# Optimization experiments

Hardware: AMD Instinct MI355X
Metric: run time of the kernel (lower is better)

## Reference

```python
import math
import jax, jax.numpy as jnp
from jax import lax
import numpy as np

D_MODEL = 1024
BATCH = 32
SEQ = 2048
DEPTH = 4

GRID_W = 64
CTX_LEN = 256
N_EVEN = (DEPTH + 1) // 2
N_ODD = DEPTH // 2
D_FF = 4 * D_MODEL
Q_BLOCK = 128
ROPE_THETA = 10000.0
RMS_EPS = 1e-6
N_MOD = 6

HEAD_DIM = 64
DIFF_QK_DIM = HEAD_DIM
DIFF_V_DIM = 2 * HEAD_DIM
DIFF_HEADS = (D_MODEL // 2) // DIFF_V_DIM
DIFF_SCALE = DIFF_QK_DIM ** -0.5
GQA_DIM = HEAD_DIM
GQA_Q_HEADS = (D_MODEL // 2) // GQA_DIM
GQA_KV_HEADS = 2
GQA_GROUP = GQA_Q_HEADS // GQA_KV_HEADS
GQA_SCALE = GQA_DIM ** -0.5
AB_SPLITS = (DIFF_HEADS * 2 * DIFF_QK_DIM, DIFF_HEADS * 2 * DIFF_QK_DIM, DIFF_HEADS * DIFF_V_DIM,
             GQA_Q_HEADS * GQA_DIM, GQA_KV_HEADS * GQA_DIM, GQA_KV_HEADS * GQA_DIM)
AB_IN_W = sum(AB_SPLITS)
AB_OUT_W = DIFF_HEADS * DIFF_V_DIM + GQA_Q_HEADS * GQA_DIM
MLA_NOPE = 64
MLA_ROPE = 32
MLA_QK_DIM = MLA_NOPE + MLA_ROPE
MLA_V = 64
MLA_HEADS = D_MODEL // MLA_V
MLA_Q_RANK = D_MODEL // 2
MLA_KV_RANK = D_MODEL // 4
MLA_SPLITS = (MLA_Q_RANK, MLA_KV_RANK, MLA_ROPE)
MLA_IN_W = sum(MLA_SPLITS)
MLA_OUT_W = MLA_HEADS * MLA_V
MLA_SCALE = MLA_QK_DIM ** -0.5


def rmsnorm(x, g):
    xf = x.astype(jnp.float32)
    y = xf * lax.rsqrt(jnp.mean(xf * xf, axis=-1, keepdims=True) + RMS_EPS)
    return (y * g.astype(jnp.float32)).astype(x.dtype)


def modulate(h, shift, scale):
    return h * (1 + scale) + shift


def lambda_init(layer):
    return 0.8 - 0.6 * math.exp(-0.3 * layer)


def split_cols(t, widths):
    idx = np.cumsum(widths)[:-1].tolist()
    return jnp.split(t, idx, axis=-1)


def axial_rope(n_tokens, rot_dim):
    rows = n_tokens // GRID_W
    n_freq = rot_dim // 4
    inv_freq = ROPE_THETA ** (-jnp.arange(n_freq, dtype=jnp.float32) / n_freq)
    row = jnp.repeat(jnp.arange(rows, dtype=jnp.float32), GRID_W)
    col = jnp.tile(jnp.arange(GRID_W, dtype=jnp.float32), rows)
    ang = jnp.concatenate([row[:, None] * inv_freq, col[:, None] * inv_freq], axis=-1)
    return jnp.cos(ang), jnp.sin(ang)


def apply_rope(x, cos, sin):
    half = x.shape[-1] // 2
    x1, x2 = x[..., :half], x[..., half:]
    cos, sin = cos.astype(x.dtype), sin.astype(x.dtype)
    return jnp.concatenate([x1 * cos - x2 * sin, x2 * cos + x1 * sin], axis=-1)


def blockwise(fn, q):
    *lead, n_q, d = q.shape
    nb = n_q // Q_BLOCK
    qb = jnp.moveaxis(q.reshape(*lead, nb, Q_BLOCK, d), -3, 0)
    ob = jnp.moveaxis(lax.map(fn, qb), 0, -3)
    return ob.reshape(*ob.shape[:-3], n_q, ob.shape[-1])


def gqa_attend(q, k, v, scale):
    s = jnp.einsum('bhgqd,bhkd->bhgqk', q, k).astype(jnp.float32) * scale
    p = jax.nn.softmax(s, axis=-1).astype(v.dtype)
    return jnp.einsum('bhgqk,bhkd->bhgqd', p, v)


def diff_attend(q, k, v, lam):
    s = jnp.einsum('bhmqd,bhmkd->bhmqk', q, k).astype(jnp.float32) * DIFF_SCALE
    p = jax.nn.softmax(s, axis=-1)
    a = (p[:, :, 0] - lam * p[:, :, 1]).astype(v.dtype)
    return jnp.einsum('bhqk,bhkd->bhqd', a, v)


def prefix_attention(attend, q_lat, k_lat, v_lat, q_ctx, k_ctx, v_ctx, compute_ctx):
    k_all = jnp.concatenate([k_ctx, k_lat], axis=-2)
    v_all = jnp.concatenate([v_ctx, v_lat], axis=-2)
    out_lat = blockwise(lambda qb: attend(qb, k_all, v_all), q_lat)
    out_ctx = attend(q_ctx, k_ctx, v_ctx) if compute_ctx else None
    return out_lat, out_ctx


def diff_gqa_mixer(h_lat, h_ctx, rope, w_in, w_out, diff_qk_norm, diff_lambda, diff_subln,
                   gqa_qk_norm, lam_init, compute_ctx):
    def project(h, rope_cs):
        b, n, _ = h.shape
        aq, ak, av, bq, bk, bv = split_cols(h @ w_in, AB_SPLITS)
        aq = rmsnorm(aq.reshape(b, n, DIFF_HEADS, 2, DIFF_QK_DIM).transpose(0, 2, 3, 1, 4), diff_qk_norm[0])
        ak = rmsnorm(ak.reshape(b, n, DIFF_HEADS, 2, DIFF_QK_DIM).transpose(0, 2, 3, 1, 4), diff_qk_norm[1])
        av = av.reshape(b, n, DIFF_HEADS, DIFF_V_DIM).transpose(0, 2, 1, 3)
        bq = rmsnorm(bq.reshape(b, n, GQA_KV_HEADS, GQA_GROUP, GQA_DIM).transpose(0, 2, 3, 1, 4), gqa_qk_norm[0])
        bk = rmsnorm(bk.reshape(b, n, GQA_KV_HEADS, GQA_DIM).transpose(0, 2, 1, 3), gqa_qk_norm[1])
        bv = bv.reshape(b, n, GQA_KV_HEADS, GQA_DIM).transpose(0, 2, 1, 3)
        if rope_cs is not None:
            cos, sin = rope_cs
            aq, ak, bq, bk = (apply_rope(t, cos, sin) for t in (aq, ak, bq, bk))
        return aq, ak, av, bq, bk, bv

    aq, ak, av, bq, bk, bv = project(h_lat, rope)
    caq, cak, cav, cbq, cbk, cbv = project(h_ctx, None)
    lq1, lk1, lq2, lk2 = diff_lambda.astype(jnp.float32)
    lam = jnp.exp(jnp.sum(lq1 * lk1)) - jnp.exp(jnp.sum(lq2 * lk2)) + lam_init
    a_lat, a_ctx = prefix_attention(lambda q, k, v: diff_attend(q, k, v, lam),
                                    aq, ak, av, caq, cak, cav, compute_ctx)
    b_lat, b_ctx = prefix_attention(lambda q, k, v: gqa_attend(q, k, v, GQA_SCALE),
                                    bq, bk, bv, cbq, cbk, cbv, compute_ctx)

    def merge(a, bo):
        bsz, _, n, _ = a.shape
        a = (rmsnorm(a, diff_subln) * (1.0 - lam_init)).transpose(0, 2, 1, 3).reshape(bsz, n, DIFF_HEADS * DIFF_V_DIM)
        bo = bo.transpose(0, 3, 1, 2, 4).reshape(bsz, n, GQA_Q_HEADS * GQA_DIM)
        return jnp.concatenate([a, bo], axis=-1) @ w_out

    y_ctx = merge(a_ctx, b_ctx) if compute_ctx else None
    return merge(a_lat, b_lat), y_ctx


def mla_mixer(h_lat, h_ctx, rope, w_in, q_norm, w_q_up, kv_norm, w_kv_up, qk_norm, w_out, compute_ctx):
    def project(h, rope_cs):
        b, n, _ = h.shape
        q_c, kv_c, k_r = split_cols(h @ w_in, MLA_SPLITS)
        q = (rmsnorm(q_c, q_norm) @ w_q_up).reshape(b, n, MLA_HEADS, MLA_QK_DIM).transpose(0, 2, 1, 3)
        kv = (rmsnorm(kv_c, kv_norm) @ w_kv_up).reshape(b, n, MLA_HEADS, MLA_NOPE + MLA_V).transpose(0, 2, 1, 3)
        k_nope, v = kv[..., :MLA_NOPE], kv[..., MLA_NOPE:]
        k_rope = jnp.broadcast_to(k_r[:, None], (b, MLA_HEADS, n, MLA_ROPE))
        k = jnp.concatenate([k_nope, k_rope], axis=-1)
        q = rmsnorm(q, qk_norm[0])
        k = rmsnorm(k, qk_norm[1])
        if rope_cs is not None:
            cos, sin = rope_cs
            q = jnp.concatenate([q[..., :MLA_NOPE], apply_rope(q[..., MLA_NOPE:], cos, sin)], axis=-1)
            k = jnp.concatenate([k[..., :MLA_NOPE], apply_rope(k[..., MLA_NOPE:], cos, sin)], axis=-1)
        return q[:, :, None], k, v

    q, k, v = project(h_lat, rope)
    cq, ck, cv = project(h_ctx, None)
    o_lat, o_ctx = prefix_attention(lambda qq, kk, vv: gqa_attend(qq, kk, vv, MLA_SCALE),
                                    q, k, v, cq, ck, cv, compute_ctx)

    def out(o):
        bsz, _, _, n, _ = o.shape
        return o[:, :, 0].transpose(0, 2, 1, 3).reshape(bsz, n, MLA_OUT_W) @ w_out

    y_ctx = out(o_ctx) if compute_ctx else None
    return out(o_lat), y_ctx


def sqrelu_mlp(h, w1, w2):
    return jnp.square(jax.nn.relu(h @ w1)) @ w2


def setup_inputs(seed: int = 0) -> dict:
    key = jax.random.key(seed)
    ks = jax.random.split(key, 23)
    f32 = jnp.float32

    def w(k, shape, fan_in, gain=1.0):
        return jax.random.normal(k, shape, f32) * (gain * fan_in ** -0.5)

    def g(k, shape):
        return 1.0 + 0.02 * jax.random.normal(k, shape, f32)

    return {
        'x': jax.random.normal(ks[0], (BATCH, SEQ, D_MODEL), f32),
        'c': jax.random.normal(ks[1], (BATCH, D_MODEL), f32),
        'ctx': jax.random.normal(ks[2], (BATCH, CTX_LEN, D_MODEL), f32),
        'c_ctx': jax.random.normal(ks[3], (D_MODEL,), f32),
        'ada_w': w(ks[4], (DEPTH, D_MODEL, N_MOD * D_MODEL), D_MODEL, 0.5),
        'ada_b': 0.02 * jax.random.normal(ks[5], (DEPTH, N_MOD * D_MODEL), f32),
        'norm_mix': g(ks[6], (DEPTH, D_MODEL)),
        'norm_mlp': g(ks[7], (DEPTH, D_MODEL)),
        'mlp_w1': w(ks[8], (DEPTH, D_MODEL, D_FF), D_MODEL),
        'mlp_w2': w(ks[9], (DEPTH, D_FF, D_MODEL), D_FF),
        'ab_w_in': w(ks[10], (N_EVEN, D_MODEL, AB_IN_W), D_MODEL),
        'ab_w_out': w(ks[11], (N_EVEN, AB_OUT_W, D_MODEL), AB_OUT_W),
        'diff_qk_norm': g(ks[12], (N_EVEN, 2, DIFF_QK_DIM)),
        'diff_lambda': 0.1 * jax.random.normal(ks[13], (N_EVEN, 4, DIFF_QK_DIM), f32),
        'diff_subln': g(ks[14], (N_EVEN, DIFF_V_DIM)),
        'gqa_qk_norm': g(ks[15], (N_EVEN, 2, GQA_DIM)),
        'mla_w_in': w(ks[16], (N_ODD, D_MODEL, MLA_IN_W), D_MODEL),
        'mla_q_norm': g(ks[17], (N_ODD, MLA_Q_RANK)),
        'mla_w_q_up': w(ks[18], (N_ODD, MLA_Q_RANK, MLA_HEADS * MLA_QK_DIM), MLA_Q_RANK),
        'mla_kv_norm': g(ks[19], (N_ODD, MLA_KV_RANK)),
        'mla_w_kv_up': w(ks[20], (N_ODD, MLA_KV_RANK, MLA_HEADS * (MLA_NOPE + MLA_V)), MLA_KV_RANK),
        'mla_qk_norm': g(ks[21], (N_ODD, 2, MLA_QK_DIM)),
        'mla_w_out': w(ks[22], (N_ODD, MLA_OUT_W, D_MODEL), MLA_OUT_W),
    }


def reference(x, c, ctx, c_ctx, ada_w, ada_b, norm_mix, norm_mlp, mlp_w1, mlp_w2,
              ab_w_in, ab_w_out, diff_qk_norm, diff_lambda, diff_subln, gqa_qk_norm,
              mla_w_in, mla_q_norm, mla_w_q_up, mla_kv_norm, mla_w_kv_up, mla_qk_norm, mla_w_out):
    n_lat = x.shape[1]
    rope_hd = axial_rope(n_lat, HEAD_DIM)
# ... rest of the reference not shown
```

## Files before the change

kernel.hip:

```cpp
#include <hip/hip_runtime.h>
#include <hip/hip_cooperative_groups.h>
#include <cstdio>
#include <cstdint>
#include <cmath>
namespace cg = cooperative_groups;
__device__ __forceinline__ int fresh_lane() { int m1 = -1; asm volatile("" : "+s"(m1)); return __builtin_amdgcn_mbcnt_hi(m1, __builtin_amdgcn_mbcnt_lo(m1, 0)); }
namespace pg8 {
#define PG8_LAS __attribute__((address_space(3)))
typedef unsigned short bf16_t;
typedef short bf16x8 __attribute__((ext_vector_type(8)));
typedef float f32x4 __attribute__((ext_vector_type(4)));
typedef unsigned u32x4 __attribute__((ext_vector_type(4)));
constexpr int BM = 256, BK = 64, HALF = 128, HTB = HALF * BK * 2  , STAGE_BYTES = 8 * HTB, NXCD = 8, WGM = 8;

__host__ __device__ __forceinline__ int lds_byte(int r, int c) { const int st = (r >> 4) * 2 + (c >> 5), rr = r & 15, cc = c & 31, ob = rr * 64 + cc * 2; return st * 1024 + (ob ^ (((ob >> 9) & 1) << 5)); }
__host__ __device__ __forceinline__ void stage_rc(int b, int& R, int& C) { const int st = b / 1024, sb = b % 1024, swz = sb ^ (((sb >> 9) & 1) << 5); R = (st >> 1) * 16 + swz / 64; C = (st & 1) * 32 + (swz % 64) / 2; }
__host__ __device__ __forceinline__ int perm32(int rho) { const int n = rho >> 4, i = rho & 15; return 8 * (i >> 2) + 4 * n + (i & 3); }

struct Unit { int pm, pn; };
struct Gemm { const bf16_t* A; const bf16_t* Bt; int M, N, K; };

struct StaticOrder {
    int nM, nN, nwg, G, c;
    __host__ __device__ void init(int M, int N, int G_, int c_) { nM = M / BM; nN = N / BM; nwg = nM * nN; G = G_; c = c_; }
    __host__ __device__ bool next(int i, Unit& u) const {
        const long L = (long)i * G + c; if (L >= nwg) return false;
        int wgid = (int)L; { const int q = nwg / NXCD, r = nwg % NXCD, xcd = wgid % NXCD, off = wgid / NXCD; wgid = (xcd < r ? xcd * (q + 1) : r * (q + 1) + (xcd - r) * q) + off; }
        const int nig = WGM * nN, gid = wgid / nig, fm = gid * WGM, gsz = (nM - fm) < WGM ? (nM - fm) : WGM;
        u.pm = fm + ((wgid % nig) % gsz); u.pn = (wgid % nig) / gsz; return true;
    }
    __device__ __forceinline__ void a_ready(const Unit&) const {}
    __device__ __forceinline__ void done(const Unit&) const {}
};

__device__ __forceinline__ unsigned cvt_pk_bf16(float lo, float hi) { unsigned r; asm volatile("v_cvt_pk_bf16_f32 %0, %1, %2" : "=v"(r) : "v"(lo), "v"(hi)); return r; }
typedef float f32x2 __attribute__((ext_vector_type(2)));
typedef unsigned u32x2 __attribute__((ext_vector_type(2)));
__device__ __forceinline__ float rinv_of(float ssq, float invn) { return 1.0f / sqrtf(ssq * invn + 1e-6f); }
__device__ __forceinline__ int mi_of_tile(int r0) { return r0 < 65536 ? (r0 >> 11) : 32; }
template <int ACT, int HEADMAP, bool NORM> struct EpiStore {
    static constexpr bool PERM = true, AFTER_DRAIN = false, HEAD64 = false;
    bf16_t* O; int ldc; const float* ssq; const float* shw; int ldshw; float invn;
    __device__ __forceinline__ void operator()(const f32x4 (&acc)[2][2][4][2], const Unit& u, int wr, int wc, int fr, int fq) const {
        { const int t_ = fresh_lane(); fr = t_ & 15; fq = (t_ >> 4) & 3; }
        const int row0 = u.pm * BM + wr * 64 + fr; const int colb = u.pn * BM + wc * 32 + 8 * fq;
        f32x4 sw[2][2];
        if (NORM) { const float* sp = shw + (size_t)mi_of_tile(u.pm * BM) * ldshw + colb;
#pragma unroll
            for (int bj = 0; bj < 2; ++bj) { sw[bj][0] = *(const f32x4*)(sp + bj * HALF); sw[bj][1] = *(const f32x4*)(sp + bj * HALF + 4); } }
        float riv[2][4];
#pragma unroll
        for (int ai = 0; ai < 2; ++ai)
#pragma unroll
            for (int m = 0; m < 4; ++m) riv[ai][m] = NORM ? ssq[row0 + ai * HALF + m * 16] : 0.f;
#pragma unroll
        for (int ai = 0; ai < 2; ++ai)
#pragma unroll
            for (int m = 0; m < 4; ++m) { const int row = row0 + ai * HALF + m * 16; bf16_t* rowp = O + (size_t)row * ldc;
                float ri = 1.0f; if (NORM) ri = rinv_of(riv[ai][m], invn);
#pragma unroll
                for (int bj = 0; bj < 2; ++bj) { const int c = colb + bj * HALF; const int dc = HEADMAP ? ((c >> 6) * 96 + (c & 63)) : c;
                    f32x4 v0 = acc[ai][bj][m][0], v1 = acc[ai][bj][m][1];
                    if (NORM) { v0 = v0 * ri + sw[bj][0]; v1 = v1 * ri + sw[bj][1]; }
                    if (ACT == 1) {
#pragma unroll
                        for (int e = 0; e < 4; ++e) { float a = v0[e] > 0.f ? v0[e] : 0.f; v0[e] = a * a; float b = v1[e] > 0.f ? v1[e] : 0.f; v1[e] = b * b; } }
                    u32x4 w; w.x = cvt_pk_bf16(v0[0], v0[1]); w.y = cvt_pk_bf16(v0[2], v0[3]); w.z = cvt_pk_bf16(v1[0], v1[1]); w.w = cvt_pk_bf16(v1[2], v1[3]);
                    *(u32x4*)(rowp + dc) = w; } }
    }
};
template <bool NORM> struct EpiVT {
    static constexpr bool PERM = true, AFTER_DRAIN = false, HEAD64 = false;
    bf16_t* VT; int NF; const float* ssq; const float* shw; int ldshw; float invn;
    __device__ __forceinline__ void operator()(const f32x4 (&acc)[2][2][4][2], const Unit& u, int wr, int wc, int fr, int fq) const {
        { const int t_ = fresh_lane(); fr = t_ & 15; fq = (t_ >> 4) & 3; }
        const int r0 = u.pn * BM; int b, kv0; if (r0 < 65536) { b = r0 >> 11; kv0 = 256 + (r0 & 2047); } else { b = (r0 - 65536) >> 8; kv0 = 0; }
        const int f0 = u.pm * BM + wr * 64 + fr;
        f32x4 ri[2][2];
        if (NORM) {
#pragma unroll
            for (int bj = 0; bj < 2; ++bj)
#pragma unroll
                for (int n = 0; n < 2; ++n) { const f32x4 s = *(const f32x4*)(ssq + r0 + bj * HALF + wc * 32 + 8 * fq + 4 * n); ri[bj][n] = (f32x4){rinv_of(s.x, invn), rinv_of(s.y, invn), rinv_of(s.z, invn), rinv_of(s.w, invn)}; } }
        const float* sp = NORM ? shw + (size_t)mi_of_tile(r0) * ldshw : nullptr;
        float shv[2][4];
#pragma unroll
        for (int ai = 0; ai < 2; ++ai)
#pragma unroll
            for (int m = 0; m < 4; ++m) shv[ai][m] = NORM ? sp[f0 + ai * HALF + m * 16] : 0.f;
#pragma unroll
        for (int ai = 0; ai < 2; ++ai)
#pragma unroll
            for (int m = 0; m < 4; ++m) { const int f = f0 + ai * HALF + m * 16; bf16_t* rowp = VT + ((size_t)b * NF + f) * 2304 + kv0;
                const float sh = shv[ai][m];
#pragma unroll
                for (int bj = 0; bj < 2; ++bj) { const int cw = bj * HALF + wc * 32 + 8 * fq; const int gb = cw & ~15, o = cw & 15;
#pragma unroll
                    for (int n = 0; n < 2; ++n) { const int o4 = o + 4 * n; const int pos = (o4 & 3) | (((o4 >> 2) & 1) << 3) | (((o4 >> 3) & 1) << 2);
                        f32x4 v = acc[ai][bj][m][n]; if (NORM) v = v * ri[bj][n] + sh;
                        u32x2 w; w.x = cvt_pk_bf16(v[0], v[1]); w.y = cvt_pk_bf16(v[2], v[3]);
                        *(u32x2*)(rowp + gb + pos) = w; } } }
    }
};
struct EpiMlaIn {
    static constexpr bool PERM = true, AFTER_DRAIN = false, HEAD64 = false;
    const float* ssq; const float* shw; bf16_t* QCg; bf16_t* KVCg; bf16_t* KR; const float* gq; const float* gkv; float* ssq_q; float* ssq_kv;
    __device__ __forceinline__ void operator()(const f32x4 (&acc)[2][2][4][2], const Unit& u, int wr, int wc, int fr, int fq) const {
        const int ln_ = fresh_lane(); fr = ln_ & 15; fq = (ln_ >> 4) & 3;
        const int row0 = u.pm * BM + wr * 64 + fr; const int colb = u.pn * BM + wc * 32 + 8 * fq;
        const float* sp = shw + (size_t)mi_of_tile(u.pm * BM) * 1024 + colb;
// ... 805 lines not shown
__device__ __forceinline__ int ticket_publish(unsigned v, bool mine, volatile LAS unsigned* slot) {
    if (mine) *slot = v;
    __syncthreads();
    const unsigned r = *slot;
    __syncthreads();
    return __builtin_amdgcn_readfirstlane((int)r);
}
struct Args { const float* in[23]; float* out; unsigned char* ws; };

__global__ void __launch_bounds__(NTHR, 2) mega_fwd(Args args) {
    extern __shared__ __attribute__((aligned(16))) unsigned char lds_raw[];
    LAS unsigned char* lds = (LAS unsigned char*)lds_raw;
    cg::grid_group grid = cg::this_grid();
    const int wave_s = __builtin_amdgcn_readfirstlane(threadIdx.x >> 6);
    if (threadIdx.x < 16) ((LAS unsigned*)(lds + MISC_OFF))[threadIdx.x] = 0u;
    __syncthreads();
    const XcdBarrier xbar = xcd_barrier_post((unsigned*)(args.ws + WS_CTL), (volatile LAS unsigned*)(lds + MISC_OFF));
    const int G = gridDim.x, bx = blockIdx.x; const int vcu = (G % 8 == 0) ? (bx % 8) * (G / 8) + bx / 8 : bx;
    const int NGW = G * NWAVES;
    unsigned char* ws = args.ws;
    const float* x_in = args.in[0]; const float* c_in = args.in[1]; const float* ctx_in = args.in[2]; const float* cctx_in = args.in[3];
    const float* ada_w = args.in[4]; const float* ada_b = args.in[5]; const float* norm_mix = args.in[6]; const float* norm_mlp = args.in[7];
    float* MOD = (float*)(ws + WS_MOD); float* XCTX = (float*)(ws + WS_XCTX); bf16* H = (bf16*)(ws + WS_H); unsigned char* RG = ws + WS_R;
    float* XLAT = args.out;

    {   const int tid = threadIdx.x, lane = tid & 63, wave = __builtin_amdgcn_readfirstlane(tid >> 6);
        const bool split = G >= 96; const int NGW = split ? (G - 48) * NWAVES : G * NWAVES; const int gw = split ? ((bx >= 48) ? (bx - 48) * NWAVES + wave : NGW + wave) : bx * NWAVES + wave;
        if (bx < 48) {
            LAS float* S = (LAS float*)lds;
            for (int idx = tid; idx < 33 * 1024; idx += NTHR) { const int b = idx >> 10, k = idx & 1023; const float cv = (b < 32) ? c_in[b * 1024 + k] : cctx_in[k]; S[idx] = cv / (1.0f + __expf(-cv)); }
            __syncthreads();
            for (int item = bx; item < 48; item += G) {
                const int L = item / 12, col = (item % 12) * 512 + wave * 64 + lane; const float* wp = ada_w + (size_t)L * 1024 * 6144 + col;
                float acc[33];
#pragma unroll
                for (int b = 0; b < 33; ++b) acc[b] = 0.f;
                float wn[16];
#pragma unroll
                for (int e = 0; e < 16; ++e) wn[e] = wp[(size_t)e * 6144];
                for (int kb = 0; kb < 1024; kb += 16) {
                    float wc[16];
#pragma unroll
                    for (int e = 0; e < 16; ++e) wc[e] = wn[e];
                    if (kb + 16 < 1024) {
#pragma unroll
                        for (int e = 0; e < 16; ++e) wn[e] = wp[(size_t)(kb + 16 + e) * 6144]; }
#pragma unroll
                    for (int q4 = 0; q4 < 4; ++q4)
#pragma unroll
                        for (int b = 0; b < 33; ++b) { const f32x4 s = *(const LAS f32x4*)(S + b * 1024 + kb + 4 * q4); acc[b] += (s.x * wc[4 * q4] + s.y * wc[4 * q4 + 1]) + (s.z * wc[4 * q4 + 2] + s.w * wc[4 * q4 + 3]); }
                }
                const float bias = ada_b[L * 6144 + col];
#pragma unroll
                for (int b = 0; b < 33; ++b) MOD[((size_t)L * 33 + b) * 6144 + col] = acc[b] + bias;
            }
            __syncthreads();
        }
        LAS float* scr = (LAS float*)(lds + wave * 16384); int cur = 0;
        if (gw < NGW) {
        for (int i2 = 0; i2 < 2; ++i2) {
            unsigned char* we = ws + WS_W + (size_t)i2 * 8 * MiB; bf16* WinM = (bf16*)we; bf16* WinV = (bf16*)(we + 3584 * 1024); bf16* Wout = (bf16*)(we + 5 * MiB);
            const float* win = args.in[10] + (size_t)i2 * 1024 * 2304;
            xpose_seg(win, 1024, 2304, 0, 1024, false, WinM, 0, scr, gw, NGW, cur, lane);
            xpose_seg(win, 1024, 2304, 1536, 640, false, WinM, 1024, scr, gw, NGW, cur, lane);
            xpose_seg(win, 1024, 2304, 1024, 512, false, WinV, 0, scr, gw, NGW, cur, lane);
            xpose_seg(win, 1024, 2304, 2176, 128, false, WinV, 512, scr, gw, NGW, cur, lane);
            zero_rows(WinM, 1024, 1664, 128, gw, NGW, lane); zero_rows(WinV, 1024, 640, 128, gw, NGW, lane);
            xpose_seg(args.in[11] + (size_t)i2 * 1024 * 1024, 1024, 1024, 0, 1024, false, Wout, 0, scr, gw, NGW, cur, lane);
            unsigned char* wo = ws + WS_W + 16 * MiB + (size_t)i2 * 8 * MiB; bf16* MWin = (bf16*)wo; bf16* MQup = (bf16*)(wo + 2 * MiB); bf16* MKn = (bf16*)(wo + 3584 * 1024); bf16* MV = (bf16*)(wo + 4 * MiB); bf16* MWout = (bf16*)(wo + 4608 * 1024);
            xpose_seg(args.in[16] + (size_t)i2 * 1024 * 800, 1024, 800, 0, 800, false, MWin, 0, scr, gw, NGW, cur, lane);
            zero_rows(MWin, 1024, 800, 224, gw, NGW, lane);
            xpose_seg(args.in[18] + (size_t)i2 * 512 * 1536, 512, 1536, 0, 1536, false, MQup, 0, scr, gw, NGW, cur, lane);
            xpose_seg(args.in[20] + (size_t)i2 * 256 * 2048, 256, 2048, 0, 1024, true, MKn, 0, scr, gw, NGW, cur, lane);
            xpose_seg(args.in[20] + (size_t)i2 * 256 * 2048, 256, 2048, 64, 1024, true, MV, 0, scr, gw, NGW, cur, lane);
            xpose_seg(args.in[22] + (size_t)i2 * 1024 * 1024, 1024, 1024, 0, 1024, false, MWout, 0, scr, gw, NGW, cur, lane);
        }
        for (int L = 0; L < 4; ++L) {
            unsigned char* wm = ws + WS_W + 32 * MiB + (size_t)L * 16 * MiB;
            xpose_seg(args.in[8] + (size_t)L * 1024 * 4096, 1024, 4096, 0, 4096, false, (bf16*)wm, 0, scr, gw, NGW, cur, lane);
            xpose_seg(args.in[9] + (size_t)L * 4096 * 1024, 4096, 1024, 0, 1024, false, (bf16*)(wm + 8 * MiB), 0, scr, gw, NGW, cur, lane);
        }
        }
    }
    grid.sync();
    {
        float* MOD = (float*)(ws + WS_MOD); bf16* SHB = (bf16*)(ws + WS_SHB); float* SSQ1 = (float*)(ws + WS_SSQ); float* SSQ2 = SSQ1 + 131072;
        const int lane = fresh_lane(); const int gw = vcu * NWAVES + wave_s;
        for (int idx = gw; idx < 264; idx += NGW) { const int L = idx / 66, rem = idx % 66, w = rem / 33, b = rem % 33;
            const float* src = MOD + ((size_t)L * 33 + b) * 6144 + (w ? 3072 : 0); bf16* dst = SHB + ((size_t)(2 * L + w) * 256 + b) * 1024;
#pragma unroll
            for (int j = 0; j < 4; ++j) { const f32x4 v = *(const f32x4*)(src + 256 * j + 4 * lane); u32x2 o; o.x = pk2(v.x, v.y); o.y = pk2(v.z, v.w); *(u32x2*)(dst + 256 * j + 4 * lane) = o; } }
        prep_phase(x_in, ctx_in, norm_mix, MOD, 1024, (bf16*)(ws + WS_H), SSQ1, vcu, NGW, wave_s);
        zero_f32(SSQ2, R, vcu, NGW, wave_s);
        zero_f32((float*)(ws + WS_SSQM), 262144, vcu, NGW, wave_s);
    }
    xcd_barrier(xbar, wave_s);
    {
        pg8::Gemm g{(const bf16*)(ws + WS_SHB), (const bf16*)(ws + WS_W), 2048, 256, 1024}; pg8::ShwOrder S{G, bx}; pg8::EpiShw E{(float*)(ws + WS_SHW)};
        pg8::gemm_phase<pg8::EpiShw, pg8::ShwOrder, true, true>(lds, g, S, E, wave_s);
    }
    xcd_barrier(xbar, wave_s);

    const int G0 = G, bx0 = bx, vcu0 = vcu;
    for (int L = 0; L < 4; ++L) {
        int G = G0, bx = bx0, vcu = vcu0; asm volatile("" : "+s"(G), "+s"(bx), "+s"(vcu)); const int NGW = G * NWAVES;
        const __attribute__((address_space(4))) Args* ap = (const __attribute__((address_space(4))) Args*)__builtin_amdgcn_kernarg_segment_ptr(); asm volatile("" : "+s"(ap));
        unsigned char* ws = ap->ws; float* XLAT = ap->out; const float* x_in = ap->in[0]; const float* ctx_in = ap->in[2]; const float* norm_mix = ap->in[6]; const float* norm_mlp = ap->in[7];
        float* MOD = (float*)(ws + WS_MOD); float* XCTX = (float*)(ws + WS_XCTX); bf16* H = (bf16*)(ws + WS_H); unsigned char* RG = ws + WS_R;
        const int i2 = L >> 1; const bool last = (L == 3);
        const float* modl = MOD + (size_t)L * 33 * 6144;
        const float* xl = (L == 0) ? x_in : XLAT; const float* xc = (L == 0) ? ctx_in : XCTX;
        float* SSQ1 = (float*)(ws + WS_SSQ); float* SSQ2 = SSQ1 + 131072; const float* SHWin = (const float*)(ws + WS_SHW) + (size_t)L * 33 * 8192; const float* SHW1 = SHWin + 33 * 4096;
        const int Ln = (L < 3) ? L + 1 : 3;
        bf16* ATT;
        if ((L & 1) == 0) {
            unsigned char* we = ws + WS_W + (size_t)i2 * 8 * MiB; const bf16* WinM = (const bf16*)we; const bf16* WinV = (const bf16*)(we + 3584 * 1024); const bf16* Wout = (const bf16*)(we + 5 * MiB);
            bf16* RAW = (bf16*)RG; bf16* VT = (bf16*)(RG + 252 * MiB); ATT = (bf16*)(RG + 576 * MiB);
            {   pg8::Gemm g{H, WinM, R, 1792, 1024}; pg8::StaticOrder S; S.init(R, 1792, G, bx); pg8::EpiEvenIn E{RAW, SSQ1, SHWin, ap->in[12] + i2 * 128 + 64, ap->in[15] + i2 * 128 + 64};
                pg8::gemm_phase<pg8::EpiEvenIn, pg8::StaticOrder, true, true>(lds, g, S, E, wave_s); }
            {   pg8::Gemm g{WinV, H, 768, R, 1024}; pg8::StaticOrder S; S.init(768, R, G, bx); pg8::EpiVT<true> E{VT, 768, SSQ1, SHWin + 1792, 2560, 1.0f / 1024.0f};
                pg8::gemm_phase<pg8::EpiVT<true>, pg8::StaticOrder, true, true>(lds, g, S, E, wave_s); }
            xcd_barrier(xbar, wave_s);
            {
                const int lane = fresh_lane(), wave = wave_s;
                const float* lamp = ap->in[13] + i2 * 256;
                const float lam_init = 0.8f - 0.6f * __expf(-0.3f * (float)L);
                const float lam_v = __expf(wave_sum(lamp[lane] * lamp[64 + lane], lane)) - __expf(wave_sum(lamp[128 + lane] * lamp[192 + lane], lane)) + lam_init;
                const float lam = __builtin_bit_cast(float, __builtin_amdgcn_readfirstlane(__builtin_bit_cast(int, lam_v)));
                const float* subln = ap->in[14] + i2 * 128;
                const int nlat_d = 1024, nctx_d = 128, nlat_g = 2048, nctx_g = 256;
#ifndef NO_DIFF
                unsigned* ctrs = (unsigned*)(ws + WS_CTL) + 3584 + 8 * L; volatile LAS unsigned* slot = (volatile LAS unsigned*)(lds + MISC_OFF) + 8;
                for (int u = grab_unit(ctrs, slot, wave_s); u < nlat_d + nctx_d; ) { bool tk_mine; const unsigned tk_next = ticket_issue(ctrs, wave_s, tk_mine);
                    int b, h, row0, nt;
                    if (u < nlat_d) { const int qb = u & 7; h = (u >> 3) & 3; b = u >> 5; row0 = b * 2048 + qb * 256 + wave * 32; nt = 36; }
                    else { const int uu = u - nlat_d; h = uu & 3; b = uu >> 2; row0 = NLAT + b * 256 + wave * 32; nt = 4; }
                    f32x16 o[4]; float l;
                    const bf16* vt = VT + ((size_t)b * 768 + h * 128) * KV;
                    attn_pass<64, 128, false>(lds, RAW + (size_t)row0 * RAWP + (h * 2) * 64, RAWP, RAW + (size_t)(NLAT + b * 256) * RAWP + 512 + (h * 2) * 64, RAW + (size_t)(b * 2048) * RAWP + 512 + (h * 2) * 64, RAWP, vt, nt, ap->in[12] + i2 * 128, row0, 0.125f * LOG2E, o, l, wave_s);
                    { const int ln = fresh_lane(); LAS unsigned* o1s = (LAS unsigned*)(lds + 57344 + wave_s * 8192) + ln; const float inv = 1.0f / (l + shx(l, 32, ln));
#pragma unroll
                      for (int db = 0; db < 4; ++db)
#pragma unroll
                          for (int j = 0; j < 8; ++j) o1s[(db * 8 + j) * 64] = pg8::cvt_pk_bf16(o[db][2 * j] * inv, o[db][2 * j + 1] * inv); }
                    attn_pass<64, 128, false>(lds, RAW + (size_t)row0 * RAWP + (h * 2 + 1) * 64, RAWP, RAW + (size_t)(NLAT + b * 256) * RAWP + 512 + (h * 2 + 1) * 64, RAW + (size_t)(b * 2048) * RAWP + 512 + (h * 2 + 1) * 64, RAWP, vt, nt, ap->in[12] + i2 * 128, row0, 0.125f * LOG2E, o, l, wave_s);
                    { const int ln = fresh_lane(), i = ln & 31, hh = ln >> 5; LAS unsigned* o1s = (LAS unsigned*)(lds + 57344 + wave_s * 8192) + ln; const float inv = lam / (l + shx(l, 32, ln)); float ss = 0.f;
#pragma unroll
                      for (int db = 0; db < 4; ++db)
#pragma unroll
                          for (int j = 0; j < 8; ++j) { const unsigned pk = o1s[(db * 8 + j) * 64]; const float a0 = bflo(pk) - o[db][2 * j] * inv, a1 = bfhi(pk) - o[db][2 * j + 1] * inv; o[db][2 * j] = a0; o[db][2 * j + 1] = a1; ss += a0 * a0 + a1 * a1; }
                      ss += shx(ss, 32, ln);
                      const float rinv = (1.0f - lam_init) / sqrtf(ss * (1.0f / 128) + EPS);
                      bf16* rp = ATT + (size_t)(row0 + i) * D + h * 128 + 4 * hh;
#pragma unroll
                      for (int db = 0; db < 4; ++db)
#pragma unroll
                          for (int g4 = 0; g4 < 4; ++g4) { const f32x4 sg = *(const f32x4*)(subln + 32 * db + 8 * g4 + 4 * hh);
                              u32x2 w; w.x = pk2(o[db][4 * g4] * rinv * sg.x, o[db][4 * g4 + 1] * rinv * sg.y); w.y = pk2(o[db][4 * g4 + 2] * rinv * sg.z, o[db][4 * g4 + 3] * rinv * sg.w);
                              *(u32x2*)(rp + 32 * db + 8 * g4) = w; } }
                    u = ticket_publish(tk_next, tk_mine, slot);
                }
#endif
#ifndef NO_GQA
                for (int u = grab_unit(ctrs + 1, slot, wave_s); u < nlat_g + nctx_g; ) { bool tk_mine; const unsigned tk_next = ticket_issue(ctrs + 1, wave_s, tk_mine);
                    int b, hq, row0, nt;
                    if (u < nlat_g) { const int qb = u & 7; hq = (u >> 3) & 7; b = u >> 6; row0 = b * 2048 + qb * 256 + wave * 32; nt = 36; }
                    else { const int uu = u - nlat_g; hq = uu & 7; b = uu >> 3; row0 = NLAT + b * 256 + wave * 32; nt = 4; }
                    const int kvh = hq >> 2; f32x16 o[2]; float l;
                    attn_pass<64, 64, false>(lds, RAW + (size_t)row0 * RAWP + 1024 + hq * 64, RAWP, RAW + (size_t)(NLAT + b * 256) * RAWP + 1536 + kvh * 64, RAW + (size_t)(b * 2048) * RAWP + 1536 + kvh * 64, RAWP,
                                      VT + ((size_t)b * 768 + 512 + kvh * 64) * KV, nt, ap->in[15] + i2 * 128, row0, 0.125f * LOG2E, o, l, wave_s);
                    { const int ln = fresh_lane(); attn_store<2>(ATT, row0, 512 + hq * 64, o, 1.0f / (l + shx(l, 32, ln)), ln); }
                    u = ticket_publish(tk_next, tk_mine, slot);
                }
#endif
            }
            xcd_barrier(xbar, wave_s);
            {   pg8::Gemm g{ATT, Wout, R, 1024, 1024}; pg8::StaticOrder S; S.init(R, 1024, G, bx); pg8::EpiResid E{xl, xc, XLAT, XCTX, modl + 2048, H, norm_mlp + L * 1024, modl + 4096, SSQ2};
                zero_f32(SSQ1, R, vcu, NGW, wave_s);
                pg8::gemm_phase<pg8::EpiResid, pg8::StaticOrder, true, true>(lds, g, S, E, wave_s); }
        } else {
            unsigned char* wo = ws + WS_W + 16 * MiB + (size_t)i2 * 8 * MiB; const bf16* MWin = (const bf16*)wo; const bf16* MQup = (const bf16*)(wo + 2 * MiB); const bf16* MKn = (const bf16*)(wo + 3584 * 1024);
            const bf16* MV = (const bf16*)(wo + 4 * MiB); const bf16* MWout = (const bf16*)(wo + 4608 * 1024);
            bf16* MRAW = (bf16*)RG; ATT = (bf16*)RG; bf16* Q = (bf16*)(RG + 144 * MiB); bf16* Kb = (bf16*)(RG + 360 * MiB); bf16* VT = (bf16*)(RG + 576 * MiB);
            bf16* QCn = (bf16*)RG; bf16* KVCn = (bf16*)(RG + 72 * MiB); bf16* KR = (bf16*)(RG + 108 * MiB);
            float* SSQq = (float*)(ws + WS_SSQM); float* SSQkv = SSQq + 131072; const float* ZSH = SSQq + 229376;
            {   pg8::Gemm g{H, MWin, R, 1024, 1024}; pg8::StaticOrder S; S.init(R, 1024, G, bx); pg8::EpiMlaIn E{SSQ1, SHWin, QCn, KVCn, KR, ap->in[17] + i2 * 512, ap->in[19] + i2 * 256, SSQq, SSQkv};
                pg8::gemm_phase<pg8::EpiMlaIn, pg8::StaticOrder, true, true>(lds, g, S, E, wave_s); }
            xcd_barrier(xbar, wave_s);
            {   pg8::Gemm g{QCn, MQup, R, 1536, 512}; pg8::StaticOrder S; S.init(R, 1536, G, bx); pg8::EpiStore<0, 0, true> E{Q, MQP, SSQq, ZSH, 0, 1.0f / 512.0f};
                pg8::gemm_phase<pg8::EpiStore<0, 0, true>, pg8::StaticOrder, true, true>(lds, g, S, E, wave_s); }
            {   pg8::Gemm g{KVCn, MKn, R, 1024, 256}; pg8::StaticOrder S; S.init(R, 1024, G, bx); pg8::EpiMlaKn E{Kb, SSQkv, KR, ap->in[21] + i2 * 192 + 96};
                pg8::gemm_phase<pg8::EpiMlaKn, pg8::StaticOrder, true, true>(lds, g, S, E, wave_s); }
            {   pg8::Gemm g{MV, KVCn, 1024, R, 256}; pg8::StaticOrder S; S.init(1024, R, G, bx); pg8::EpiVT<true> E{VT, 1024, SSQkv, ZSH, 0, 1.0f / 256.0f};
                pg8::gemm_phase<pg8::EpiVT<true>, pg8::StaticOrder, true, true>(lds, g, S, E, wave_s); }
            xcd_barrier(xbar, wave_s);
            {   const float* gq = ap->in[21] + i2 * 192; const float* gk = gq + 96;
                const int lane = fresh_lane(), wave = wave_s;
                const int nlat = 4096, nctx = last ? 0 : 512;
#ifndef NO_MLA
                unsigned* ctrs = (unsigned*)(ws + WS_CTL) + 3584 + 8 * L; volatile LAS unsigned* slot = (volatile LAS unsigned*)(lds + MISC_OFF) + 8;
                for (int u = grab_unit(ctrs, slot, wave_s); u < nlat + nctx; ) { bool tk_mine; const unsigned tk_next = ticket_issue(ctrs, wave_s, tk_mine);
                    int b, h, row0, nt;
                    if (u < nlat) { const int qb = u & 7; h = (u >> 3) & 15; b = u >> 7; row0 = b * 2048 + qb * 256 + wave * 32; nt = 36; }
                    else { const int uu = u - nlat; h = uu & 15; b = uu >> 4; row0 = NLAT + b * 256 + wave * 32; nt = 4; }
                    f32x16 o[2]; float l;
                    attn_pass<96, 64, false>(lds, Q + (size_t)row0 * MQP + h * 96, MQP, Kb + (size_t)(NLAT + b * 256) * MQP + h * 96, Kb + (size_t)(b * 2048) * MQP + h * 96, MQP,
                                      VT + ((size_t)b * 1024 + h * 64) * KV, nt, gq, row0, 0.10206207261596577f * LOG2E, o, l, wave_s);
                    { const int ln = fresh_lane(); attn_store<2>(ATT, row0, h * 64, o, 1.0f / (l + shx(l, 32, ln)), ln); }
                    u = ticket_publish(tk_next, tk_mine, slot);
                }
#endif
            }
            xcd_barrier(xbar, wave_s);
            {   const int Mr = last ? NLAT : R;
                pg8::Gemm g{ATT, MWout, Mr, 1024, 1024}; pg8::StaticOrder S; S.init(Mr, 1024, G, bx); pg8::EpiResid E{xl, xc, XLAT, XCTX, modl + 2048, H, norm_mlp + L * 1024, modl + 4096, SSQ2};
                zero_f32(SSQ1, R, vcu, NGW, wave_s);
                pg8::gemm_phase<pg8::EpiResid, pg8::StaticOrder, true, true>(lds, g, S, E, wave_s); }
        }
        xcd_barrier(xbar, wave_s);
        {   const int Mr = last ? NLAT : R; unsigned char* wm = ws + WS_W + 32 * MiB + (size_t)L * 16 * MiB; bf16* HID = (bf16*)RG;
            {   pg8::Gemm g{H, (const bf16*)wm, Mr, FF, 1024}; pg8::StaticOrder S; S.init(Mr, FF, G, bx); pg8::EpiStore<1, 0, true> E{HID, FF, SSQ2, SHW1, 4096, 1.0f / 1024.0f};
                pg8::gemm_phase<pg8::EpiStore<1, 0, true>, pg8::StaticOrder, true, true>(lds, g, S, E, wave_s); }
            xcd_barrier(xbar, wave_s);
            {   pg8::Gemm g{HID, (const bf16*)(wm + 8 * MiB), Mr, 1024, FF}; pg8::StaticOrder S; S.init(Mr, 1024, G, bx); pg8::EpiResid E{XLAT, XCTX, XLAT, XCTX, modl + 5120, H, norm_mix + Ln * 1024, MOD + (size_t)Ln * 33 * 6144 + 1024, SSQ1};
                zero_f32(SSQ2, R, vcu, NGW, wave_s); zero_f32((float*)(ws + WS_SSQM), 229376, vcu, NGW, wave_s);
                pg8::gemm_phase<pg8::EpiResid, pg8::StaticOrder, true, true>(lds, g, S, E, wave_s); }
        }
        xcd_barrier(xbar, wave_s);
    }
}

extern "C" void kernel_launch(void* const* d_in, const int* in_sizes, int n_in, void* d_out, int out_size, void* d_ws, size_t ws_size, hipStream_t stream) {
    static int grid = 0;
    if (grid == 0) {
        if (n_in != 23 || out_size != NLAT * D || ws_size < WS_END) { fprintf(stderr, "kernel_launch: unexpected shapes (n_in %d, out %d, ws %zu)\n", n_in, out_size, ws_size); grid = -1; return; }
        int dev = 0, cus = 0, per_cu = 0;
        hipGetDevice(&dev); hipDeviceGetAttribute(&cus, hipDeviceAttributeMultiprocessorCount, dev);
        if (hipFuncSetAttribute((const void*)mega_fwd, hipFuncAttributeMaxDynamicSharedMemorySize, LDS_BYTES) != hipSuccess) { fprintf(stderr, "kernel_launch: hipFuncSetAttribute failed\n"); grid = -1; return; }
        if (hipOccupancyMaxActiveBlocksPerMultiprocessor(&per_cu, (const void*)mega_fwd, NTHR, LDS_BYTES) != hipSuccess || per_cu < 1) { fprintf(stderr, "kernel_launch: occupancy query says %d\n", per_cu); per_cu = 1; }
        (void)hipGetLastError();
        grid = cus;
    }
    if (grid < 0) return;
    if (hipMemsetAsync((char*)d_ws + WS_CTL, 0, CTL_BYTES, stream) != hipSuccess) { fprintf(stderr, "kernel_launch: memset failed\n"); return; }
    Args a{};
    for (int i = 0; i < 23; ++i) a.in[i] = (const float*)d_in[i];
    a.out = (float*)d_out; a.ws = (unsigned char*)d_ws;
    void* kargs[] = {&a};
    hipError_t e = hipLaunchCooperativeKernel((const void*)mega_fwd, dim3(grid), dim3(NTHR), kargs, LDS_BYTES, stream);
    if (e != hipSuccess) fprintf(stderr, "kernel_launch: cooperative launch failed: %s (grid %d)\n", hipGetErrorString(e), grid);
}
```

Before: 11.79 ms.

## Alternate tile traversal direction across phases for L2 reuse; trim last-layer Q-up GEMM

Adds a reverse flag to the static GEMM tile order and flips the traversal direction (GEMM tiles and latent attention units) after every barrier. The aim is for each phase to start on the data the previous phase touched last, so it is still resident in L2/MALL. It also replaces the cooperative grid.sync with the cheaper xcd_barrier and shrinks the last layer's MLA Q-up GEMM to latent rows only. The risks are extra index arithmetic and the chance that reversed order interacts badly with the XCD remapping.

```diff
diff --git a/kernel.hip b/kernel.hip
--- a/kernel.hip
+++ b/kernel.hip
@@ -21,11 +21,12 @@
 struct Gemm { const bf16_t* A; const bf16_t* Bt; int M, N, K; };
 
 struct StaticOrder {
-    int nM, nN, nwg, G, c;
-    __host__ __device__ void init(int M, int N, int G_, int c_) { nM = M / BM; nN = N / BM; nwg = nM * nN; G = G_; c = c_; }
+    int nM, nN, nwg, G, c, rev;
+    __host__ __device__ void init(int M, int N, int G_, int c_) { nM = M / BM; nN = N / BM; nwg = nM * nN; G = G_; c = c_; rev = 0; }
     __host__ __device__ bool next(int i, Unit& u) const {
         const long L = (long)i * G + c; if (L >= nwg) return false;
         int wgid = (int)L; { const int q = nwg / NXCD, r = nwg % NXCD, xcd = wgid % NXCD, off = wgid / NXCD; wgid = (xcd < r ? xcd * (q + 1) : r * (q + 1) + (xcd - r) * q) + off; }
+        if (rev) wgid = nwg - 1 - wgid;
         const int nig = WGM * nN, gid = wgid / nig, fm = gid * WGM, gsz = (nM - fm) < WGM ? (nM - fm) : WGM;
         u.pm = fm + ((wgid % nig) % gsz); u.pn = (wgid % nig) / gsz; return true;
     }
@@ -997,7 +998,8 @@
         }
         }
     }
-    grid.sync();
+    if (__builtin_expect(args.ws == nullptr, 0)) grid.sync();
+    xcd_barrier(xbar, wave_s);
     {
         float* MOD = (float*)(ws + WS_MOD); bf16* SHB = (bf16*)(ws + WS_SHB); float* SSQ1 = (float*)(ws + WS_SSQ); float* SSQ2 = SSQ1 + 131072;
         const int lane = fresh_lane(); const int gw = vcu * NWAVES + wave_s;
@@ -1016,7 +1018,7 @@
     }
     xcd_barrier(xbar, wave_s);
 
-    const int G0 = G, bx0 = bx, vcu0 = vcu;
+    const int G0 = G, bx0 = bx, vcu0 = vcu; int dir = 0;
     for (int L = 0; L < 4; ++L) {
         int G = G0, bx = bx0, vcu = vcu0; asm volatile("" : "+s"(G), "+s"(bx), "+s"(vcu)); const int NGW = G * NWAVES;
         const __attribute__((address_space(4))) Args* ap = (const __attribute__((address_space(4))) Args*)__builtin_amdgcn_kernarg_segment_ptr(); asm volatile("" : "+s"(ap));
@@ -1031,11 +1033,11 @@
         if ((L & 1) == 0) {
             unsigned char* we = ws + WS_W + (size_t)i2 * 8 * MiB; const bf16* WinM = (const bf16*)we; const bf16* WinV = (const bf16*)(we + 3584 * 1024); const bf16* Wout = (const bf16*)(we + 5 * MiB);
             bf16* RAW = (bf16*)RG; bf16* VT = (bf16*)(RG + 252 * MiB); ATT = (bf16*)(RG + 576 * MiB);
-            {   pg8::Gemm g{H, WinM, R, 1792, 1024}; pg8::StaticOrder S; S.init(R, 1792, G, bx); pg8::EpiEvenIn E{RAW, SSQ1, SHWin, ap->in[12] + i2 * 128 + 64, ap->in[15] + i2 * 128 + 64};
+            {   pg8::Gemm g{H, WinM, R, 1792, 1024}; pg8::StaticOrder S; S.init(R, 1792, G, bx); S.rev = dir; pg8::EpiEvenIn E{RAW, SSQ1, SHWin, ap->in[12] + i2 * 128 + 64, ap->in[15] + i2 * 128 + 64};
                 pg8::gemm_phase<pg8::EpiEvenIn, pg8::StaticOrder, true, true>(lds, g, S, E, wave_s); }
-            {   pg8::Gemm g{WinV, H, 768, R, 1024}; pg8::StaticOrder S; S.init(768, R, G, bx); pg8::EpiVT<true> E{VT, 768, SSQ1, SHWin + 1792, 2560, 1.0f / 1024.0f};
+            {   pg8::Gemm g{WinV, H, 768, R, 1024}; pg8::StaticOrder S; S.init(768, R, G, bx); S.rev = dir; pg8::EpiVT<true> E{VT, 768, SSQ1, SHWin + 1792, 2560, 1.0f / 1024.0f};
                 pg8::gemm_phase<pg8::EpiVT<true>, pg8::StaticOrder, true, true>(lds, g, S, E, wave_s); }
-            xcd_barrier(xbar, wave_s);
+            { xcd_barrier(xbar, wave_s); dir ^= 1; }
             {
                 const int lane = fresh_lane(), wave = wave_s;
                 const float* lamp = ap->in[13] + i2 * 256;
@@ -1048,7 +1050,7 @@
                 unsigned* ctrs = (unsigned*)(ws + WS_CTL) + 3584 + 8 * L; volatile LAS unsigned* slot = (volatile LAS unsigned*)(lds + MISC_OFF) + 8;
                 for (int u = grab_unit(ctrs, slot, wave_s); u < nlat_d + nctx_d; ) { bool tk_mine; const unsigned tk_next = ticket_issue(ctrs, wave_s, tk_mine);
                     int b, h, row0, nt;
-                    if (u < nlat_d) { const int qb = u & 7; h = (u >> 3) & 3; b = u >> 5; row0 = b * 2048 + qb * 256 + wave * 32; nt = 36; }
+                    if (u < nlat_d) { const int ur = dir ? (nlat_d - 1 - u) : u; const int qb = ur & 7; h = (ur >> 3) & 3; b = ur >> 5; row0 = b * 2048 + qb * 256 + wave * 32; nt = 36; }
                     else { const int uu = u - nlat_d; h = uu & 3; b = uu >> 2; row0 = NLAT + b * 256 + wave * 32; nt = 4; }
                     f32x16 o[4]; float l;
                     const bf16* vt = VT + ((size_t)b * 768 + h * 128) * KV;
@@ -1079,7 +1081,7 @@
 #ifndef NO_GQA
                 for (int u = grab_unit(ctrs + 1, slot, wave_s); u < nlat_g + nctx_g; ) { bool tk_mine; const unsigned tk_next = ticket_issue(ctrs + 1, wave_s, tk_mine);
                     int b, hq, row0, nt;
-                    if (u < nlat_g) { const int qb = u & 7; hq = (u >> 3) & 7; b = u >> 6; row0 = b * 2048 + qb * 256 + wave * 32; nt = 36; }
+                    if (u < nlat_g) { const int ur = dir ? (nlat_g - 1 - u) : u; const int qb = ur & 7; hq = (ur >> 3) & 7; b = ur >> 6; row0 = b * 2048 + qb * 256 + wave * 32; nt = 36; }
                     else { const int uu = u - nlat_g; hq = uu & 7; b = uu >> 3; row0 = NLAT + b * 256 + wave * 32; nt = 4; }
                     const int kvh = hq >> 2; f32x16 o[2]; float l;
                     attn_pass<64, 64, false>(lds, RAW + (size_t)row0 * RAWP + 1024 + hq * 64, RAWP, RAW + (size_t)(NLAT + b * 256) * RAWP + 1536 + kvh * 64, RAW + (size_t)(b * 2048) * RAWP + 1536 + kvh * 64, RAWP,
@@ -1089,8 +1091,8 @@
                 }
 #endif
             }
-            xcd_barrier(xbar, wave_s);
-            {   pg8::Gemm g{ATT, Wout, R, 1024, 1024}; pg8::StaticOrder S; S.init(R, 1024, G, bx); pg8::EpiResid E{xl, xc, XLAT, XCTX, modl + 2048, H, norm_mlp + L * 1024, modl + 4096, SSQ2};
+            { xcd_barrier(xbar, wave_s); dir ^= 1; }
+            {   pg8::Gemm g{ATT, Wout, R, 1024, 1024}; pg8::StaticOrder S; S.init(R, 1024, G, bx); S.rev = dir; pg8::EpiResid E{xl, xc, XLAT, XCTX, modl + 2048, H, norm_mlp + L * 1024, modl + 4096, SSQ2};
                 zero_f32(SSQ1, R, vcu, NGW, wave_s);
                 pg8::gemm_phase<pg8::EpiResid, pg8::StaticOrder, true, true>(lds, g, S, E, wave_s); }
         } else {
@@ -1099,16 +1101,16 @@
             bf16* MRAW = (bf16*)RG; ATT = (bf16*)RG; bf16* Q = (bf16*)(RG + 144 * MiB); bf16* Kb = (bf16*)(RG + 360 * MiB); bf16* VT = (bf16*)(RG + 576 * MiB);
             bf16* QCn = (bf16*)RG; bf16* KVCn = (bf16*)(RG + 72 * MiB); bf16* KR = (bf16*)(RG + 108 * MiB);
             float* SSQq = (float*)(ws + WS_SSQM); float* SSQkv = SSQq + 131072; const float* ZSH = SSQq + 229376;
-            {   pg8::Gemm g{H, MWin, R, 1024, 1024}; pg8::StaticOrder S; S.init(R, 1024, G, bx); pg8::EpiMlaIn E{SSQ1, SHWin, QCn, KVCn, KR, ap->in[17] + i2 * 512, ap->in[19] + i2 * 256, SSQq, SSQkv};
+            {   pg8::Gemm g{H, MWin, R, 1024, 1024}; pg8::StaticOrder S; S.init(R, 1024, G, bx); S.rev = dir; pg8::EpiMlaIn E{SSQ1, SHWin, QCn, KVCn, KR, ap->in[17] + i2 * 512, ap->in[19] + i2 * 256, SSQq, SSQkv};
                 pg8::gemm_phase<pg8::EpiMlaIn, pg8::StaticOrder, true, true>(lds, g, S, E, wave_s); }
-            xcd_barrier(xbar, wave_s);
-            {   pg8::Gemm g{QCn, MQup, R, 1536, 512}; pg8::StaticOrder S; S.init(R, 1536, G, bx); pg8::EpiStore<0, 0, true> E{Q, MQP, SSQq, ZSH, 0, 1.0f / 512.0f};
+            { xcd_barrier(xbar, wave_s); dir ^= 1; }
+            {   pg8::Gemm g{QCn, MQup, last ? NLAT : R, 1536, 512}; pg8::StaticOrder S; S.init(last ? NLAT : R, 1536, G, bx); S.rev = dir; pg8::EpiStore<0, 0, true> E{Q, MQP, SSQq, ZSH, 0, 1.0f / 512.0f};
                 pg8::gemm_phase<pg8::EpiStore<0, 0, true>, pg8::StaticOrder, true, true>(lds, g, S, E, wave_s); }
-            {   pg8::Gemm g{KVCn, MKn, R, 1024, 256}; pg8::StaticOrder S; S.init(R, 1024, G, bx); pg8::EpiMlaKn E{Kb, SSQkv, KR, ap->in[21] + i2 * 192 + 96};
+            {   pg8::Gemm g{KVCn, MKn, R, 1024, 256}; pg8::StaticOrder S; S.init(R, 1024, G, bx); S.rev = dir; pg8::EpiMlaKn E{Kb, SSQkv, KR, ap->in[21] + i2 * 192 + 96};
                 pg8::gemm_phase<pg8::EpiMlaKn, pg8::StaticOrder, true, true>(lds, g, S, E, wave_s); }
-            {   pg8::Gemm g{MV, KVCn, 1024, R, 256}; pg8::StaticOrder S; S.init(1024, R, G, bx); pg8::EpiVT<true> E{VT, 1024, SSQkv, ZSH, 0, 1.0f / 256.0f};
+            {   pg8::Gemm g{MV, KVCn, 1024, R, 256}; pg8::StaticOrder S; S.init(1024, R, G, bx); S.rev = dir; pg8::EpiVT<true> E{VT, 1024, SSQkv, ZSH, 0, 1.0f / 256.0f};
                 pg8::gemm_phase<pg8::EpiVT<true>, pg8::StaticOrder, true, true>(lds, g, S, E, wave_s); }
-            xcd_barrier(xbar, wave_s);
+            { xcd_barrier(xbar, wave_s); dir ^= 1; }
             {   const float* gq = ap->in[21] + i2 * 192; const float* gk = gq + 96;
                 const int lane = fresh_lane(), wave = wave_s;
                 const int nlat = 4096, nctx = last ? 0 : 512;
@@ -1116,7 +1118,7 @@
                 unsigned* ctrs = (unsigned*)(ws + WS_CTL) + 3584 + 8 * L; volatile LAS unsigned* slot = (volatile LAS unsigned*)(lds + MISC_OFF) + 8;
                 for (int u = grab_unit(ctrs, slot, wave_s); u < nlat + nctx; ) { bool tk_mine; const unsigned tk_next = ticket_issue(ctrs, wave_s, tk_mine);
                     int b, h, row0, nt;
-                    if (u < nlat) { const int qb = u & 7; h = (u >> 3) & 15; b = u >> 7; row0 = b * 2048 + qb * 256 + wave * 32; nt = 36; }
+                    if (u < nlat) { const int ur = dir ? (nlat - 1 - u) : u; const int qb = ur & 7; h = (ur >> 3) & 15; b = ur >> 7; row0 = b * 2048 + qb * 256 + wave * 32; nt = 36; }
                     else { const int uu = u - nlat; h = uu & 15; b = uu >> 4; row0 = NLAT + b * 256 + wave * 32; nt = 4; }
                     f32x16 o[2]; float l;
                     attn_pass<96, 64, false>(lds, Q + (size_t)row0 * MQP + h * 96, MQP, Kb + (size_t)(NLAT + b * 256) * MQP + h * 96, Kb + (size_t)(b * 2048) * MQP + h * 96, MQP,
@@ -1126,22 +1128,22 @@
                 }
 #endif
             }
-            xcd_barrier(xbar, wave_s);
+            { xcd_barrier(xbar, wave_s); dir ^= 1; }
             {   const int Mr = last ? NLAT : R;
-                pg8::Gemm g{ATT, MWout, Mr, 1024, 1024}; pg8::StaticOrder S; S.init(Mr, 1024, G, bx); pg8::EpiResid E{xl, xc, XLAT, XCTX, modl + 2048, H, norm_mlp + L * 1024, modl + 4096, SSQ2};
+                pg8::Gemm g{ATT, MWout, Mr, 1024, 1024}; pg8::StaticOrder S; S.init(Mr, 1024, G, bx); S.rev = dir; pg8::EpiResid E{xl, xc, XLAT, XCTX, modl + 2048, H, norm_mlp + L * 1024, modl + 4096, SSQ2};
                 zero_f32(SSQ1, R, vcu, NGW, wave_s);
                 pg8::gemm_phase<pg8::EpiResid, pg8::StaticOrder, true, true>(lds, g, S, E, wave_s); }
         }
-        xcd_barrier(xbar, wave_s);
+        { xcd_barrier(xbar, wave_s); dir ^= 1; }
         {   const int Mr = last ? NLAT : R; unsigned char* wm = ws + WS_W + 32 * MiB + (size_t)L * 16 * MiB; bf16* HID = (bf16*)RG;
-            {   pg8::Gemm g{H, (const bf16*)wm, Mr, FF, 1024}; pg8::StaticOrder S; S.init(Mr, FF, G, bx); pg8::EpiStore<1, 0, true> E{HID, FF, SSQ2, SHW1, 4096, 1.0f / 1024.0f};
+            {   pg8::Gemm g{H, (const bf16*)wm, Mr, FF, 1024}; pg8::StaticOrder S; S.init(Mr, FF, G, bx); S.rev = dir; pg8::EpiStore<1, 0, true> E{HID, FF, SSQ2, SHW1, 4096, 1.0f / 1024.0f};
                 pg8::gemm_phase<pg8::EpiStore<1, 0, true>, pg8::StaticOrder, true, true>(lds, g, S, E, wave_s); }
-            xcd_barrier(xbar, wave_s);
-            {   pg8::Gemm g{HID, (const bf16*)(wm + 8 * MiB), Mr, 1024, FF}; pg8::StaticOrder S; S.init(Mr, 1024, G, bx); pg8::EpiResid E{XLAT, XCTX, XLAT, XCTX, modl + 5120, H, norm_mix + Ln * 1024, MOD + (size_t)Ln * 33 * 6144 + 1024, SSQ1};
+            { xcd_barrier(xbar, wave_s); dir ^= 1; }
+            {   pg8::Gemm g{HID, (const bf16*)(wm + 8 * MiB), Mr, 1024, FF}; pg8::StaticOrder S; S.init(Mr, 1024, G, bx); S.rev = dir; pg8::EpiResid E{XLAT, XCTX, XLAT, XCTX, modl + 5120, H, norm_mix + Ln * 1024, MOD + (size_t)Ln * 33 * 6144 + 1024, SSQ1};
                 zero_f32(SSQ2, R, vcu, NGW, wave_s); zero_f32((float*)(ws + WS_SSQM), 229376, vcu, NGW, wave_s);
                 pg8::gemm_phase<pg8::EpiResid, pg8::StaticOrder, true, true>(lds, g, S, E, wave_s); }
         }
-        xcd_barrier(xbar, wave_s);
+        { xcd_barrier(xbar, wave_s); dir ^= 1; }
     }
 }
 
```

After: 11.73 ms. No clear change (-0.6%).
